# Performance work log

Hardware: AMD Instinct MI355X
Metric: run time of the kernel (lower is better)

## Reference

```python
import math
import jax, jax.numpy as jnp
from jax import lax
import numpy as np

D_MODEL = 1024
BATCH = 8
SEQ = 2048
DEPTH = 1
DEC_BATCH = 128
DEC_SEQ = 8

M_HEADS = 4
M_V = (2 * D_MODEL) // M_HEADS
M_QK = M_V // 2
M_QK_W = M_HEADS * M_QK
M_V_W = M_HEADS * M_V
S_INNER = 2 * D_MODEL
S_HEADDIM = 64
S_HEADS = S_INNER // S_HEADDIM
S_GROUPS = 4
S_HPG = S_HEADS // S_GROUPS
S_STATE = 128
S_CONV_CH = S_INNER + 2 * S_GROUPS * S_STATE
CONV_W = 4
D_FF = 2816
CHUNK = 128
EPS = 1e-6
N_MOD = 9
SPLITS = (M_QK_W, M_QK_W, M_V_W, M_V_W, M_HEADS, M_HEADS, S_INNER, S_CONV_CH, S_HEADS, D_MODEL, D_MODEL)
IN_W = 2 * M_QK_W + 2 * M_V_W + 2 * M_HEADS + S_INNER + S_CONV_CH + S_HEADS + 2 * D_MODEL


def _rmsnorm(x, g):
    x32 = x.astype(jnp.float32)
    y = x32 * lax.rsqrt(jnp.mean(x32 * x32, axis=-1, keepdims=True) + EPS)
    return (y * g.astype(jnp.float32)).astype(x.dtype)


def _modulate(xn, shift, scale):
    return xn * (1.0 + scale[:, None, :]) + shift[:, None, :]


def _swiglu(u, w1, w3, w2):
    return (jax.nn.silu(u @ w1) * (u @ w3)) @ w2


def _split_cols(a):
    idx = np.cumsum(np.array(SPLITS))[:-1].tolist()
    return jnp.split(a, idx, axis=-1)


def _causal_conv(x, buf, w, b):
    T = x.shape[1]
    xp = jnp.concatenate([buf, x], axis=1)
    out = xp[:, 0:T] * w[0]
    for j in range(1, CONV_W):
        out = out + xp[:, j:j + T] * w[j]
    return out + b, xp[:, -(CONV_W - 1):]


def _to_chunks(a, L):
    B, T = a.shape[0], a.shape[1]
    return jnp.moveaxis(a.reshape((B, T // L, L) + a.shape[2:]), 1, 0)


def _from_chunks(a):
    a = jnp.moveaxis(a, 0, 1)
    return a.reshape((a.shape[0], a.shape[1] * a.shape[2]) + a.shape[3:])


def _mlstm(q, k, v, i_pre, f_pre, C0, n0, m0):
    T = q.shape[1]
    L = math.gcd(T, CHUNK)
    f32 = jnp.float32
    q = q.astype(f32)
    k = k.astype(f32) * (M_QK ** -0.5)
    v = v.astype(f32)
    ig = i_pre.astype(f32)
    lf = jax.nn.log_sigmoid(f_pre.astype(f32))
    mask = jnp.tril(jnp.ones((L, L), dtype=bool))[None, :, :, None]

    def step(carry, inp):
        C, n, m = carry
        qc, kc, vc, ic, lfc = inp
        b = jnp.cumsum(lfc, axis=1)
        dmat = jnp.where(mask, b[:, :, None, :] - b[:, None, :, :] + ic[:, None, :, :], -jnp.inf)
        inter = b + m[:, None, :]
        mt = jnp.maximum(inter, jnp.max(dmat, axis=2))
        w_tok = jnp.exp(dmat - mt[:, :, None, :])
        w_st = jnp.exp(inter - mt)
        s = jnp.einsum('bthd,bshd->btsh', qc, kc) * w_tok
        num = jnp.einsum('btsh,bshv->bthv', s, vc) + w_st[..., None] * jnp.einsum('bthd,bhdv->bthv', qc, C)
        den = jnp.sum(s, axis=2) + w_st * jnp.einsum('bthd,bhd->bth', qc, n)
        h = num / jnp.maximum(jnp.abs(den), jnp.exp(-mt))[..., None]
        m_new = mt[:, -1]
        b_last = b[:, -1]
        ws = jnp.exp(b_last[:, None, :] - b + ic - m_new[:, None, :])
        decay = jnp.exp(b_last + m - m_new)
        C_new = decay[..., None, None] * C + jnp.einsum('bsh,bshd,bshv->bhdv', ws, kc, vc)
        n_new = decay[..., None] * n + jnp.einsum('bsh,bshd->bhd', ws, kc)
        return (C_new, n_new, m_new), h

    xs = (_to_chunks(q, L), _to_chunks(k, L), _to_chunks(v, L), _to_chunks(ig, L), _to_chunks(lf, L))
    (C1, n1, m1), h = lax.scan(step, (C0.astype(f32), n0.astype(f32), m0.astype(f32)), xs)
    return _from_chunks(h), C1, n1, m1


def _ssd(x, dt, A, Bm, Cm, h0):
    T = x.shape[1]
    L = math.gcd(T, CHUNK)
    mask = jnp.tril(jnp.ones((L, L), dtype=bool))[None, :, :, None, None]

    def step(h, inp):
        xc, dtc, bc, cc = inp
        cum = jnp.cumsum(dtc * A, axis=1)
        lmat = jnp.exp(jnp.where(mask, cum[:, :, None] - cum[:, None, :], -jnp.inf))
        xdt = xc * dtc[..., None]
        cb = jnp.einsum('btgn,bsgn->btsg', cc, bc)
        y = (jnp.einsum('btsg,btsge,bsgep->btgep', cb, lmat, xdt)
             + jnp.exp(cum)[..., None] * jnp.einsum('btgn,bgepn->btgep', cc, h))
        decay = jnp.exp(cum[:, -1:] - cum)
        h_new = (jnp.exp(cum[:, -1])[..., None, None] * h
                 + jnp.einsum('bsgn,bsge,bsgep->bgepn', bc, decay, xdt))
        return h_new, y

    xs = (_to_chunks(x, L), _to_chunks(dt, L), _to_chunks(Bm, L), _to_chunks(Cm, L))
    h1, y = lax.scan(step, h0, xs)
    return _from_chunks(y), h1


def _layer(x, c, st, p):
    C0, n0, m0, mconv0, ssm0, sconv0 = st
    Bsz, T, _ = x.shape
    f32 = jnp.float32
    mod = jax.nn.silu(c) @ p['ada_w'] + p['ada_b']
    sh1, sc1, g1, sh2, sc2, g2, sh3, sc3, g3 = jnp.split(mod, N_MOD, axis=-1)
    u = _modulate(_rmsnorm(x, p['norm_ff1']), sh1, sc1)
    x = x + 0.5 * g1[:, None, :] * _swiglu(u, p['ff1_w1'], p['ff1_w3'], p['ff1_w2'])
    u = _modulate(_rmsnorm(x, p['norm_mix']), sh2, sc2)
    mq, mk, mv, mo, mi, mf, z, xbc, dtp, ga, gb = _split_cols(u @ p['w_in'])
    qk, mconv1 = _causal_conv(jnp.concatenate([mq, mk], axis=-1), mconv0, p['m_conv_w'], p['m_conv_b'])
    qk = jax.nn.silu(qk)
    q = qk[..., :M_QK_W].reshape(Bsz, T, M_HEADS, M_QK)
    k = qk[..., M_QK_W:].reshape(Bsz, T, M_HEADS, M_QK)
    v = mv.reshape(Bsz, T, M_HEADS, M_V)
    i_pre = mi + p['m_if_b'][:M_HEADS]
    f_pre = mf + p['m_if_b'][M_HEADS:]
    hm, C1, n1, m1 = _mlstm(q, k, v, i_pre, f_pre, C0, n0, m0)
    mu = jnp.mean(hm, axis=-1, keepdims=True)
    var = jnp.mean(jnp.square(hm - mu), axis=-1, keepdims=True)
    hm = (hm - mu) * lax.rsqrt(var + EPS) * p['m_head_g'].astype(f32).reshape(M_HEADS, M_V)
    hm = hm * jax.nn.sigmoid(mo.astype(f32)).reshape(Bsz, T, M_HEADS, M_V)
    ya = hm.reshape(Bsz, T, M_V_W).astype(x.dtype) @ p['w_pa']
    xbc, sconv1 = _causal_conv(xbc, sconv0, p['s_conv_w'], p['s_conv_b'])
    xbc = jax.nn.silu(xbc).astype(f32)
    xs = xbc[..., :S_INNER].reshape(Bsz, T, S_GROUPS, S_HPG, S_HEADDIM)
    Bm = xbc[..., S_INNER:S_INNER + S_GROUPS * S_STATE].reshape(Bsz, T, S_GROUPS, S_STATE)
    Cm = xbc[..., S_INNER + S_GROUPS * S_STATE:].reshape(Bsz, T, S_GROUPS, S_STATE)
    dt = jax.nn.softplus((dtp + p['s_dt_bias']).astype(f32)).reshape(Bsz, T, S_GROUPS, S_HPG)
    A = -jnp.exp(p['s_A_log'].astype(f32)).reshape(S_GROUPS, S_HPG)
    h0 = ssm0.astype(f32).reshape(Bsz, S_GROUPS, S_HPG, S_HEADDIM, S_STATE)
    ys, h1 = _ssd(xs, dt, A, Bm, Cm, h0)
    ys = ys + p['s_D'].astype(f32).reshape(S_GROUPS, S_HPG)[..., None] * xs
    gated = ys.reshape(Bsz, T, S_INNER) * jax.nn.silu(z.astype(f32))
    gg = gated.reshape(Bsz, T, S_GROUPS, S_INNER // S_GROUPS)
    gg = gg * lax.rsqrt(jnp.mean(gg * gg, axis=-1, keepdims=True) + EPS)
    gated = gg.reshape(Bsz, T, S_INNER) * p['s_norm_g'].astype(f32)
    yb = gated.astype(x.dtype) @ p['w_pb']
    ssm1 = h1.reshape(Bsz, S_HEADS, S_HEADDIM, S_STATE)
    merged = jax.nn.sigmoid(ga) * ya + jax.nn.sigmoid(gb) * yb
    x = x + g2[:, None, :] * (merged @ p['w_out'])
    u = _modulate(_rmsnorm(x, p['norm_ff2']), sh3, sc3)
    x = x + 0.5 * g3[:, None, :] * _swiglu(u, p['ff2_w1'], p['ff2_w3'], p['ff2_w2'])
    return x, (C1, n1, m1, mconv1, ssm1, sconv1)


def setup_inputs(seed: int = 0) -> dict:
    key = jax.random.key(seed)
    ks = iter(jax.random.split(key, 48))
    f32 = jnp.float32

    def nrm(shape, scale):
        return jax.random.normal(next(ks), shape, f32) * scale

    def gain(shape):
        return 1.0 + nrm(shape, 0.05)

    D = D_MODEL
    dt0 = jnp.exp(jax.random.uniform(next(ks), (DEPTH, S_HEADS), f32, math.log(1e-3), math.log(1e-1)))
    f_bias = jnp.linspace(3.0, 6.0, M_HEADS, dtype=f32)[None, :] + nrm((DEPTH, M_HEADS), 0.1)
    return {
        'x_prompt': nrm((BATCH, SEQ, D), 1.0),
        'x_sample': nrm((DEC_BATCH, DEC_SEQ, D), 1.0),
        'c_prompt': nrm((BATCH, D), 1.0),
        'c_sample': nrm((DEC_BATCH, D), 1.0),
        'state_mlstm_C': nrm((DEPTH, DEC_BATCH, M_HEADS, M_QK, M_V), M_QK ** -0.5),
        'state_mlstm_n': nrm((DEPTH, DEC_BATCH, M_HEADS, M_QK), M_QK ** -0.5),
        'state_mlstm_m': nrm((DEPTH, DEC_BATCH, M_HEADS), 0.5),
        'state_mlstm_conv': nrm((DEPTH, DEC_BATCH, CONV_W - 1, 2 * M_QK_W), 1.0),
        'state_ssm': nrm((DEPTH, DEC_BATCH, S_HEADS, S_HEADDIM, S_STATE), 0.1),
        'state_ssm_conv': nrm((DEPTH, DEC_BATCH, CONV_W - 1, S_CONV_CH), 1.0),
        'ada_w': nrm((DEPTH, D, N_MOD * D), 0.5 * D ** -0.5),
        'ada_b': nrm((DEPTH, N_MOD * D), 0.02),
        'norm_ff1': gain((DEPTH, D)),
        'ff1_w1': nrm((DEPTH, D, D_FF), D ** -0.5),
        'ff1_w3': nrm((DEPTH, D, D_FF), D ** -0.5),
        'ff1_w2': nrm((DEPTH, D_FF, D), D_FF ** -0.5),
        'norm_mix': gain((DEPTH, D)),
        'w_in': nrm((DEPTH, D, IN_W), D ** -0.5),
        'm_conv_w': nrm((DEPTH, CONV_W, 2 * M_QK_W), CONV_W ** -0.5),
        'm_conv_b': nrm((DEPTH, 2 * M_QK_W), 0.02),
        'm_if_b': jnp.concatenate([nrm((DEPTH, M_HEADS), 0.1), f_bias], axis=-1),
        'm_head_g': gain((DEPTH, M_V_W)),
        'w_pa': nrm((DEPTH, M_V_W, D), M_V_W ** -0.5),
        's_conv_w': nrm((DEPTH, CONV_W, S_CONV_CH), CONV_W ** -0.5),
        's_conv_b': nrm((DEPTH, S_CONV_CH), 0.02),
        's_dt_bias': dt0 + jnp.log(-jnp.expm1(-dt0)),
        's_A_log': jnp.log(jax.random.uniform(next(ks), (DEPTH, S_HEADS), f32, 1.0, 16.0)),
        's_D': 1.0 + nrm((DEPTH, S_HEADS), 0.1),
        's_norm_g': gain((DEPTH, S_INNER)),
        'w_pb': nrm((DEPTH, S_INNER, D), S_INNER ** -0.5),
        'w_out': nrm((DEPTH, D, D), D ** -0.5),
        'norm_ff2': gain((DEPTH, D)),
        'ff2_w1': nrm((DEPTH, D, D_FF), D ** -0.5),
        'ff2_w3': nrm((DEPTH, D, D_FF), D ** -0.5),
        'ff2_w2': nrm((DEPTH, D_FF, D), D_FF ** -0.5),
        'final_norm': gain((D,)),
    }


def reference(x_prompt, x_sample, c_prompt, c_sample, state_mlstm_C, state_mlstm_n, state_mlstm_m,
              state_mlstm_conv, state_ssm, state_ssm_conv, ada_w, ada_b, norm_ff1, ff1_w1, ff1_w3,
              ff1_w2, norm_mix, w_in, m_conv_w, m_conv_b, m_if_b, m_head_g, w_pa, s_conv_w, s_conv_b,
              s_dt_bias, s_A_log, s_D, s_norm_g, w_pb, w_out, norm_ff2, ff2_w1, ff2_w3, ff2_w2,
# ... rest of the reference not shown
```

## Files before the change

kernel.hip:

```cpp
#include <hip/hip_runtime.h>
#include <hip/hip_cooperative_groups.h>
#include <cstdio>
#include <cstdint>
namespace cg = cooperative_groups;

#ifndef MK_LAUNCH_PER_PHASE
#define MK_LAUNCH_PER_PHASE 0
#endif

constexpr int DM = 1024, SEQ = 2048, NBP = 8, NBS = 128, TS = 8;
constexpr int MP = NBP * SEQ, MS = NBS * TS, MT = MP + MS, NBID = NBP + NBS;
constexpr int DFF = 2816, NMOD = 9 * DM;
constexpr int ZP = 13568;
constexpr int ZQ = 0, ZK = 1024, ZV = 2048, ZO = 4096, ZZ = 6144, ZX = 8192, ZGA = 11264, ZGB = 12288, ZG = 13312;
constexpr float EPS = 1e-6f;
constexpr int NTHREADS = 512;

constexpr size_t MiB = 1u << 20;
constexpr size_t WS_CTL = 0;
constexpr size_t WS_WUP1 = 1 * MiB;
constexpr size_t WS_WDN1 = WS_WUP1 + 11 * MiB;
constexpr size_t WS_WUP2 = WS_WDN1 + 6 * MiB;
constexpr size_t WS_WDN2 = WS_WUP2 + 11 * MiB;
constexpr size_t WS_WIN = WS_WDN2 + 6 * MiB;
// ... 275 lines not shown
                  asm volatile("" ::: "memory"); } }
        __syncthreads();
        const int r32 = wid * 32 + (lane & 31); float* slot = XS_ + (size_t)(u.pm * BM + r32) * 16;
        if (lane < 32) { const f32x4 pp = *(const LAS f32x4*)(P + r32 * 4); __hip_atomic_store(slot + u.pn, (pp[0] + pp[1]) + (pp[2] + pp[3]), __ATOMIC_RELAXED, __HIP_MEMORY_SCOPE_AGENT); }
        asm volatile("s_waitcnt vmcnt(0)" ::: "memory");
        if (lane == 0) __hip_atomic_fetch_add(cnt_ + 64 * u.pm, 1u, __ATOMIC_RELAXED, __HIP_MEMORY_SCOPE_AGENT);
        if (wid == 0) panel_wait(cnt_ + 64 * u.pm, 32u);
        asm volatile("s_waitcnt vmcnt(0) lgkmcnt(0)" ::: "memory");
        __syncthreads();
        if (lane < 32) { float tot = 0.f;
#pragma unroll
            for (int t = 0; t < 4; ++t) tot += __hip_atomic_load(slot + t, __ATOMIC_RELAXED, __HIP_MEMORY_SCOPE_AGENT);
            S[r32] = 1.0f / sqrtf(tot * (1.0f / DM) + EPS); }
        __syncthreads();
        f32x4 fac[2][2], shv[2][2];
#pragma unroll
        for (int bj = 0; bj < 2; ++bj)
#pragma unroll
            for (int n = 0; n < 2; ++n) { const int c = col0 + bj * HALF + n * 4; fac[bj][n] = *(const f32x4*)(gw_ + c);
                if constexpr (!FINAL) { fac[bj][n] = fac[bj][n] * (1.0f + *(const f32x4*)(scmod_ + (size_t)b * NMOD + c)); shv[bj][n] = *(const f32x4*)(shmod_ + (size_t)b * NMOD + c); } }
#pragma unroll
        for (int ai = 0; ai < 2; ++ai)
#pragma unroll
            for (int m = 0; m < 4; ++m) { const int rt = rowt + ai * HALF + m * 16; const size_t off = (size_t)(u.pm * BM + rt) * DM + col0; const float r = S[rt];
#pragma unroll
                for (int bj = 0; bj < 2; ++bj) { const f32x4 x0 = acc[ai][bj][m][0], x1 = acc[ai][bj][m][1]; const int o = bj * HALF;
                    if constexpr (FINAL) { *(f32x4*)(Yout_ + off + o) = x0 * r * fac[bj][0]; *(f32x4*)(Yout_ + off + o + 4) = x1 * r * fac[bj][1]; }
                    else { *(f32x4*)(Xout_ + off + o) = x0; *(f32x4*)(Xout_ + off + o + 4) = x1;
                        const f32x4 y0 = x0 * r * fac[bj][0] + shv[bj][0], y1 = x1 * r * fac[bj][1] + shv[bj][1];
                        if (pad_) *(u32x2*)((unsigned char*)Uout_ + off + o) = (u32x2){pack4_fp8(y0[0], y0[1], y0[2], y0[3], F8_SA), pack4_fp8(y1[0], y1[1], y1[2], y1[3], F8_SA)};
                        else { const u32x2 w0 = pack4(y0), w1 = pack4(y1); *(u32x4*)(Uout_ + off + o) = (u32x4){w0.x, w0.y, w1.x, w1.y}; } } } }
    }
};
struct EpiZin {
    static constexpr bool PERM = true, AFTER_DRAIN = false;
    bf16_t* Z; float* gates;
    __device__ __forceinline__ void operator()(const f32x4 (&acc)[2][2][4][2], const Unit& u, int wr, int wc, int fr, int fq) const {
        const int row0 = u.pm * BM + wr * 64 + fr;
        {
            const int col0 = u.pn * BM + wc * 32 + 8 * fq;
#pragma unroll
            for (int ai = 0; ai < 2; ++ai)
#pragma unroll
                for (int m = 0; m < 4; ++m) { bf16_t* rp = Z + (size_t)(row0 + ai * HALF + m * 16) * ZP + col0;
#pragma unroll
                    for (int bj = 0; bj < 2; ++bj) { const f32x4 v0 = acc[ai][bj][m][0], v1 = acc[ai][bj][m][1];
                        u32x4 w; w.x = cvt_pk_bf16(v0[0], v0[1]); w.y = cvt_pk_bf16(v0[2], v0[3]); w.z = cvt_pk_bf16(v1[0], v1[1]); w.w = cvt_pk_bf16(v1[2], v1[3]);
                        *(u32x4*)(rp + bj * HALF) = w; } }
        }
    }
};
struct EpiMerge {
    static constexpr bool PERM = true, AFTER_DRAIN = false;
    const bf16_t* Z; float* tmp; bf16_t* U;
    __device__ __forceinline__ void operator()(const f32x4 (&acc)[2][2][4][2], const Unit& u, int wr, int wc, int fr, int fq) const {
        const int row0 = u.pm * BM + wr * 64 + fr, col0 = u.pn * BM + wc * 32 + 8 * fq;
        const int zoff = u.w ? ZGB : ZGA;
#pragma unroll
        for (int ai = 0; ai < 2; ++ai)
#pragma unroll
            for (int m = 0; m < 4; ++m) { const int row = row0 + ai * HALF + m * 16;
#pragma unroll
                for (int bj = 0; bj < 2; ++bj) { const int c = col0 + bj * HALF;
                    const u32x4 gz = *(const u32x4*)(Z + (size_t)row * ZP + zoff + c);
                    f32x4 s0, s1; s0[0] = sigmoidf_(bflo(gz.x)); s0[1] = sigmoidf_(bfhi(gz.x)); s0[2] = sigmoidf_(bflo(gz.y)); s0[3] = sigmoidf_(bfhi(gz.y));
                    s1[0] = sigmoidf_(bflo(gz.z)); s1[1] = sigmoidf_(bfhi(gz.z)); s1[2] = sigmoidf_(bflo(gz.w)); s1[3] = sigmoidf_(bfhi(gz.w));
                    f32x4 v0 = s0 * acc[ai][bj][m][0], v1 = s1 * acc[ai][bj][m][1];
                    u32x4* up = (u32x4*)(U + (size_t)row * DM + c);
                    if (u.w != 0) { const u32x4 pv = *up; v0[0] += bflo(pv.x); v0[1] += bfhi(pv.x); v0[2] += bflo(pv.y); v0[3] += bfhi(pv.y); v1[0] += bflo(pv.z); v1[1] += bfhi(pv.z); v1[2] += bflo(pv.w); v1[3] += bfhi(pv.w); }
                    u32x4 w; w.x = cvt_pk_bf16(v0[0], v0[1]); w.y = cvt_pk_bf16(v0[2], v0[3]); w.z = cvt_pk_bf16(v1[0], v1[1]); w.w = cvt_pk_bf16(v1[2], v1[3]);
                    *up = w; } }
    }
};
}


struct Frame {
    LAS unsigned char* lds;
    int tid, lane, wave, G, bx;
    float* out; unsigned char* ws;
};
constexpr int PTAB_OFF = 147072;
__device__ __forceinline__ const float* pin_ld(const Frame& F, const int k) {
    const volatile LAS unsigned* T = (const volatile LAS unsigned*)(F.lds + PTAB_OFF);
    const unsigned lo = (unsigned)__builtin_amdgcn_readfirstlane((int)T[2 * k]), hi = (unsigned)__builtin_amdgcn_readfirstlane((int)T[2 * k + 1]);
    return (const float*)(((uint64_t)hi << 32) | (uint64_t)lo);
}
#define PIN(k) pin_ld(F, (k))

template <int KTOT, bool FOA, bool FOB>
__device__ __forceinline__ void small_gemm_partials(LAS unsigned char* lds, const bf16_t* A, const bf16_t* Bt, int wave, int lane) {
    const int fr = lane & 15, fq = lane >> 4; constexpr int NKS = KTOT / 256; const int T0 = wave * NKS;
    const bf16_t* ap = A + (size_t)fr * KTOT + 8 * fq; const bf16_t* bp = Bt + (size_t)fr * KTOT + 8 * fq;
    f32x4 acc[4][4];
#pragma unroll
    for (int i = 0; i < 4; ++i)
#pragma unroll
        for (int j = 0; j < 4; ++j) acc[i][j] = (f32x4){0.f, 0.f, 0.f, 0.f};
    bf16x8 a[4][4], b[4][4];
#define SG_LOAD(slot, t) do { const int T_ = T0 + (t), ko_ = 32 * T_; _Pragma("unroll") for (int i = 0; i < 4; ++i) { \
        if constexpr (FOA) a[slot][i] = *(const bf16x8*)(A + ((size_t)(i * (KTOT / 32) + T_)) * 512 + 8 * lane); else a[slot][i] = *(const bf16x8*)(ap + (size_t)(16 * i) * KTOT + ko_); \
        if constexpr (FOB) b[slot][i] = *(const bf16x8*)(Bt + ((size_t)(i * (KTOT / 32) + T_)) * 512 + 8 * lane); else b[slot][i] = *(const bf16x8*)(bp + (size_t)(16 * i) * KTOT + ko_); } } while (0)
#pragma unroll
    for (int t = 0; t < 4 && t < NKS; ++t) SG_LOAD(t, t);
    __builtin_amdgcn_sched_barrier(0);
#pragma unroll
    for (int t = 0; t < NKS; ++t) {
#pragma unroll
        for (int tn = 0; tn < 4; ++tn)
#pragma unroll
            for (int tm = 0; tm < 4; ++tm) acc[tn][tm] = __builtin_amdgcn_mfma_f32_16x16x32_bf16(b[t & 3][tn], a[t & 3][tm], acc[tn][tm], 0, 0, 0);
        __builtin_amdgcn_sched_barrier(0);
        if (t + 4 < NKS) { SG_LOAD(t & 3, t + 4); __builtin_amdgcn_sched_barrier(0); } }
#undef SG_LOAD
    LAS f32x4* PART = (LAS f32x4*)lds;
#pragma unroll
    for (int tn = 0; tn < 4; ++tn)
#pragma unroll
        for (int tm = 0; tm < 4; ++tm) PART[(wave * 16 + tn * 4 + tm) * 64 + lane] = acc[tn][tm];
}
__device__ __forceinline__ f32x4 small_gemm_sum(LAS unsigned char* lds, int tid, int j) {
    const LAS f32x4* PART = (const LAS f32x4*)lds; const int tile = 8 * j + (tid >> 6), ln = tid & 63; f32x4 sum = PART[tile * 64 + ln];
#pragma unroll
    for (int wv = 1; wv < 8; ++wv) sum += PART[(wv * 16 + tile) * 64 + ln];
// ... 132 lines not shown
            XB_SPIN(xb_ld(&bar[XB_XGEN(b.x)]) == gen, bar);
            __builtin_amdgcn_fence(__ATOMIC_ACQUIRE, "agent");
            asm volatile("s_waitcnt vmcnt(0)" ::: "memory");
        }
    }
    __syncthreads();
}


template <class SrcFn>
__device__ __forceinline__ void transpose_item(const SrcFn& src, int K, bf16_t* WT, LAS float* scr, int item, int lane, int nblk, bf16_t* WF = nullptr, int fo_row0 = 0) {
    const int kb = item / nblk, nb = item % nblk, k0 = 64 * kb, n0 = 32 * nb;
    const size_t stride = (size_t)src.stride(); const float* colp = src(n0 + (lane & 31));
    float tv[32];
#pragma unroll
    for (int i = 0; i < 32; ++i) { const int kk = 2 * i + (lane >> 5); tv[i] = colp ? colp[(size_t)(k0 + kk) * stride] : 0.f; }
#pragma unroll
    for (int i = 0; i < 32; ++i) { const int kk = 2 * i + (lane >> 5); scr[kk * 33 + (lane & 31)] = tv[i]; }
    asm volatile("s_waitcnt lgkmcnt(0)" ::: "memory");
    const int c = lane & 7;
#pragma unroll
    for (int j = 0; j < 4; ++j) { const int n = (lane >> 3) + 8 * j; const LAS float* s = scr + (8 * c) * 33 + n;
        if constexpr (SrcFn::F8) *(u32x2*)((unsigned char*)WT + (size_t)(n0 + n) * K + k0 + 8 * c) = (u32x2){pack4_fp8(s[0 * 33], s[1 * 33], s[2 * 33], s[3 * 33], F8_SW), pack4_fp8(s[4 * 33], s[5 * 33], s[6 * 33], s[7 * 33], F8_SW)};
        if constexpr (SrcFn::F8) { if (WF == nullptr) continue; }
        u32x4 o; o.x = cvt_pk_bf16(s[0 * 33], s[1 * 33]); o.y = cvt_pk_bf16(s[2 * 33], s[3 * 33]); o.z = cvt_pk_bf16(s[4 * 33], s[5 * 33]); o.w = cvt_pk_bf16(s[6 * 33], s[7 * 33]);
        if constexpr (!SrcFn::F8) *(u32x4*)(WT + (size_t)(n0 + n) * K + k0 + 8 * c) = o;
        if (WF != nullptr && n0 >= fo_row0) *(u32x4*)(WF + fo_index(n0 + n - fo_row0, k0 + 8 * c, K)) = o; }
    asm volatile("s_waitcnt lgkmcnt(0)" ::: "memory");
}
struct SrcPlain { static constexpr bool F8 = false; const float* W; int N; __device__ __forceinline__ int stride() const { return N; } __device__ __forceinline__ const float* operator()(int n) const { return W + n; } };
struct SrcPlain8 { static constexpr bool F8 = true; const float* W; int N; __device__ __forceinline__ int stride() const { return N; } __device__ __forceinline__ const float* operator()(int n) const { return W + n; } };
struct SrcUp { static constexpr bool F8 = true; const float* W1; const float* W3; __device__ __forceinline__ int stride() const { return DFF; } __device__ __forceinline__ const float* operator()(int n) const { const int T = n >> 8, i = n & 255; const uintptr_t a = (uintptr_t)W1, b = (uintptr_t)W3, msk = (uintptr_t)0 - (uintptr_t)(i >> 7);
        return (const float*)((a & ~msk) | (b & msk)) + 128 * T + (i & 127); } };
struct SrcWin { static constexpr bool F8 = false; const float* W; __device__ __forceinline__ int stride() const { return 13352; } __device__ __forceinline__ const float* operator()(int r) const { int o;
        if (r < 6144) o = r; else if (r < 8192) o = 6152 + (r - 6144); else if (r < 11264) o = 8200 + (r - 8192); else if (r < 13312) o = 11304 + (r - 11264);
        else if (r < 13320) o = 6144 + (r - 13312); else if (r < 13352) o = 11272 + (r - 13320); else return nullptr;
        return W + o; } };

template <int PPART>
__device__ __forceinline__ void phase_prep(Frame& F, const Params& p) {
    LAS float* scr = (LAS float*)(F.lds + F.wave * 16384);
    const int gw = (PPART == 0 ? F.bx : F.bx - 192) * 8 + F.wave, NGW = (PPART == 0 ? F.G : 64) * 8;
    bf16_t* wup1 = (bf16_t*)(F.ws + WS_WUP1); bf16_t* wdn1 = (bf16_t*)(F.ws + WS_WDN1); bf16_t* wup2 = (bf16_t*)(F.ws + WS_WUP2); bf16_t* wdn2 = (bf16_t*)(F.ws + WS_WDN2);
    bf16_t* win = (bf16_t*)(F.ws + WS_WIN); bf16_t* wpa = (bf16_t*)(F.ws + WS_WPA); bf16_t* wpb = (bf16_t*)(F.ws + WS_WPB); bf16_t* wout = (bf16_t*)(F.ws + WS_WOUT);
    constexpr int I_UP = (DM / 64) * (2 * DFF / 32), I_DN = (DFF / 64) * (DM / 32), I_IN = (DM / 64) * (ZP / 32), I_P = (2048 / 64) * (DM / 32), I_O = (DM / 64) * (DM / 32);
    constexpr int NITEMS = 2 * I_UP + 2 * I_DN + I_IN + 2 * I_P + I_O;
    for (int it = (PPART == 0 ? 0 : I_UP) + gw; it < (PPART == 0 ? I_UP : NITEMS); it += NGW) {
        int r = it;
        if (r < I_UP) { transpose_item(SrcUp{PIN(13), PIN(14)}, DM, wup1, scr, r, F.lane, 2 * DFF / 32); continue; } r -= I_UP;
        if (r < I_UP) { transpose_item(SrcUp{PIN(32), PIN(33)}, DM, wup2, scr, r, F.lane, 2 * DFF / 32); continue; } r -= I_UP;
        if (r < I_DN) { transpose_item(SrcPlain8{PIN(15), DM}, DFF, wdn1, scr, r, F.lane, DM / 32, (bf16_t*)(F.ws + WS_FDN1)); continue; } r -= I_DN;
        if (r < I_DN) { transpose_item(SrcPlain8{PIN(34), DM}, DFF, wdn2, scr, r, F.lane, DM / 32, (bf16_t*)(F.ws + WS_FDN2)); continue; } r -= I_DN;
        if (r < I_IN) { transpose_item(SrcWin{PIN(17)}, DM, win, scr, r, F.lane, ZP / 32, (bf16_t*)(F.ws + WS_FG), ZG); continue; } r -= I_IN;
        if (r < I_P) { transpose_item(SrcPlain{PIN(22), DM}, 2048, wpa, scr, r, F.lane, DM / 32, (bf16_t*)(F.ws + WS_FPA)); continue; } r -= I_P;
        if (r < I_P) { transpose_item(SrcPlain{PIN(29), DM}, 2048, wpb, scr, r, F.lane, DM / 32, (bf16_t*)(F.ws + WS_FPB)); continue; } r -= I_P;
        transpose_item(SrcPlain{PIN(30), DM}, DM, wout, scr, r, F.lane, DM / 32, (bf16_t*)(F.ws + WS_FOUT));
    }
    __syncthreads();
}
__device__ __forceinline__ void phase_silu_c(Frame& F, const Params& p) {
    const int ch = F.bx * NTHREADS + F.tid;
    if (ch < 144 * 128) { const int r = ch >> 7, k = 8 * (ch & 127); float x[8];
        if (r < NBID) { const float* cr = (r < NBP ? PIN(2) + (size_t)r * DM : PIN(3) + (size_t)(r - NBP) * DM) + k; const f32x4 c0 = *(const f32x4*)cr, c1 = *(const f32x4*)(cr + 4);
#pragma unroll
            for (int e = 0; e < 4; ++e) { x[e] = siluf_(c0[e]); x[4 + e] = siluf_(c1[e]); } }
        else {
#pragma unroll
            for (int e = 0; e < 8; ++e) x[e] = 0.f; }
        *(u32x4*)((bf16_t*)(F.ws + WS_SC) + fo_index(r, k, DM)) = pack8(x, 1.0f); }
}
__device__ __forceinline__ void phase_adaln(Frame& F, const Params& p) {
    const float* ada_w = PIN(10); const float* ada_b = PIN(11); float* mod = (float*)(F.ws + WS_MOD); const bf16_t* SCF = (const bf16_t*)(F.ws + WS_SC);
    LAS f32x4* PART = (LAS f32x4*)F.lds;
    const int lane = F.lane, w = F.wave, fr = lane & 15, fq = lane >> 4;
    const int t0 = F.bx < 64 ? 3 * F.bx : 192 + 2 * (F.bx - 64), nT = F.bx < 64 ? 3 : 2;
    f32x4 acc[3][9];
#pragma unroll
    for (int t = 0; t < 3; ++t)
#pragma unroll
        for (int rt = 0; rt < 9; ++rt) acc[t][rt] = (f32x4){0.f, 0.f, 0.f, 0.f};
#pragma unroll 1
    for (int ks = 0; ks < 4; ++ks) {
        const int k0 = 128 * w + 32 * ks + 8 * fq, kb = 4 * w + ks;
        bf16x8 af[9];
#pragma unroll
        for (int rt = 0; rt < 9; ++rt) af[rt] = *(const bf16x8*)(SCF + ((size_t)(rt * (DM / 32) + kb)) * 512 + 8 * lane);
#pragma unroll
        for (int t = 0; t < 3; ++t) if (t < nT) {
            float wv[8];
#pragma unroll
            for (int j = 0; j < 8; ++j) wv[j] = ada_w[(size_t)(k0 + j) * NMOD + 16 * (t0 + t) + fr];
            bf16x8 bfr; { const u32x4 tt = pack8(wv, 1.0f); bfr = __builtin_bit_cast(bf16x8, tt); }
#pragma unroll
            for (int rt = 0; rt < 9; ++rt) acc[t][rt] = __builtin_amdgcn_mfma_f32_16x16x32_bf16(af[rt], bfr, acc[t][rt], 0, 0, 0); }
    }
#pragma unroll
    for (int t = 0; t < 3; ++t) if (t < nT) {
        __syncthreads();
#pragma unroll
        for (int rt = 0; rt < 9; ++rt) PART[(w * 9 + rt) * 64 + lane] = acc[t][rt];
        __syncthreads();
        for (int idx = F.tid; idx < 9 * 64; idx += NTHREADS) { const int rt = idx >> 6, ln = idx & 63; f32x4 sum = PART[rt * 64 + ln];
#pragma unroll
            for (int ww = 1; ww < 8; ++ww) sum += PART[(ww * 9 + rt) * 64 + ln];
            const int n = 16 * (t0 + t) + (ln & 15); const float bv = ada_b[n];
#pragma unroll
            for (int r = 0; r < 4; ++r) { const int row = 16 * rt + 4 * (ln >> 4) + r; if (row < NBID) mod[(size_t)row * NMOD + n] = sum[r] + bv; } } }
}

// ... 486 lines not shown
              for (int j = 0; j < 8; ++j) hn[j] = eall * hh[j];
#pragma unroll
              for (int s = 0; s < 8; ++s) { const float xw = s < 4 ? xw0[s & 3] : xw1[s & 3]; float y = 0.f;
#pragma unroll
                  for (int j = 0; j < 8; ++j) { hn[j] += xw * Bn[s][j]; y += Cn[s][j] * hh[j]; }
                  yp[s] = y; }
              f32x4 o0 = {hn[0], hn[1], hn[2], hn[3]}, o1 = {hn[4], hn[5], hn[6], hn[7]};
              __builtin_nontemporal_store(o0, (f32x4*)(hout + (size_t)row * 128)); __builtin_nontemporal_store(o1, (f32x4*)(hout + (size_t)row * 128 + 4));
#pragma unroll
              for (int s = 0; s < 8; ++s) { float y = yp[s]; y += __shfl_xor(y, 1); y += __shfl_xor(y, 2); y += __shfl_xor(y, 4); y += __shfl_xor(y, 8); yp[s] = y; }
              if (n8 == 0) { *(LAS f32x4*)(YP + row * 8) = (f32x4){yp[0], yp[1], yp[2], yp[3]}; *(LAS f32x4*)(YP + row * 8 + 4) = (f32x4){yp[4], yp[5], yp[6], yp[7]}; } }
      } }
    __syncthreads();
    { const int row = tid, el = row >> 6, pp = row & 63, e = g * 8 + el; const float De = PIN(27)[e];
#pragma unroll
      for (int t = 0; t < 8; ++t) { const float cumt = SC2[el * 32 + t]; float y = SC2[el * 32 + 24 + t] * YP[row * 8 + t];
#pragma unroll
          for (int s = 0; s < 8; ++s) if (s <= t) y += CB[t * 8 + s] * expf(cumt - SC2[el * 32 + s]) * XDt[row * 8 + s];
          y += De * XF[t * 512 + row];
          YS[(size_t)(m0 + t) * 2048 + e * 64 + pp] = (bf16_t)(cvt_pk_bf16(y, 0.f) & 0xffffu); } }
}

#ifndef IT_MASK
#define IT_MASK 15
#endif
__device__ __forceinline__ void phase_mixer(Frame& F, const Params& p, const int itm = IT_MASK) {
    if (itm & 1) { for (int it = F.bx; it < 256; it += F.G) { const int x = it & 7, j = it >> 3, pair = x * 4 + (j >> 3); mlstm_prompt_item(F, p, pair >> 2, pair & 3, j & 7); } }
    if (itm & 2) { for (int it = F.bx; it < 256; it += F.G) { const int x = it & 7, j = it >> 3, grp = x * 4 + (j >> 3); ssd_prompt_item(F, p, grp >> 2, (grp & 3) * 8 + (j & 7)); } }
    if (itm & 4) { for (int it = F.bx; it < 4 * (NBS - NS_EARLY); it += F.G) mlstm_sample_item(F, p, NS_EARLY + (it >> 2), it & 3); }
    if (itm & 8) { for (int it = F.bx; it < 4 * (NBS - NS_EARLY); it += F.G) ssd_sample_item(F, p, NS_EARLY + (it >> 2), it & 3); }
}

__device__ __forceinline__ void phase_finish(Frame& F, const Params& p) {
    const bf16_t* Z = (const bf16_t*)(F.ws + WS_ZIN); const bf16_t* NUM = (const bf16_t*)(F.ws + WS_NUM); const bf16_t* YS = (const bf16_t*)(F.ws + WS_YS);
    const float* DEN = (const float*)(F.ws + WS_DEN); bf16_t* HA = (bf16_t*)(F.ws + WS_HA); bf16_t* HB = (bf16_t*)(F.ws + WS_HB);
    const float* hg = PIN(21); const float* sg = PIN(28);
    const int gwv = F.bx * 8 + F.wave, NGW = F.G * 8, lane = F.lane;
    for (int m = gwv; m < MT; m += NGW) {
#pragma unroll
        for (int h = 0; h < 4; ++h) {
            float x[8], o[8], gz[8]; unpack8(*(const u32x4*)(NUM + (size_t)m * 2048 + h * 512 + 8 * lane), x);
            float s = 0.f;
#pragma unroll
            for (int e = 0; e < 8; ++e) s += x[e];
            const float mu = wave_sum(s) * (1.0f / 512.0f); float q = 0.f;
#pragma unroll
            for (int e = 0; e < 8; ++e) { x[e] -= mu; q += x[e] * x[e]; }
            const float var = wave_sum(q) * (1.0f / 512.0f), Dv = DEN[(size_t)m * 4 + h];
            const float rs = 1.0f / sqrtf(var + EPS * Dv * Dv);
            unpack8(*(const u32x4*)(Z + (size_t)m * ZP + ZO + h * 512 + 8 * lane), gz);
            const f32x4 g0 = *(const f32x4*)(hg + h * 512 + 8 * lane), g1 = *(const f32x4*)(hg + h * 512 + 8 * lane + 4);
#pragma unroll
            for (int e = 0; e < 8; ++e) o[e] = x[e] * rs * (e < 4 ? g0[e & 3] : g1[e & 3]) * sigmoidf_(gz[e]);
            *(u32x4*)(m < MP ? HA + (size_t)m * 2048 + h * 512 + 8 * lane : HA + (size_t)MP * 2048 + fo_index(m - MP, h * 512 + 8 * lane, 2048)) = pack8(o, 1.0f);
        }
#pragma unroll
        for (int gq = 0; gq < 4; ++gq) {
            float y[8], zz[8]; unpack8(*(const u32x4*)(YS + (size_t)m * 2048 + gq * 512 + 8 * lane), y); unpack8(*(const u32x4*)(Z + (size_t)m * ZP + ZZ + gq * 512 + 8 * lane), zz);
            float q = 0.f;
#pragma unroll
            for (int e = 0; e < 8; ++e) { y[e] *= siluf_(zz[e]); q += y[e] * y[e]; }
            const float rs = 1.0f / sqrtf(wave_sum(q) * (1.0f / 512.0f) + EPS);
            const f32x4 g0 = *(const f32x4*)(sg + gq * 512 + 8 * lane), g1 = *(const f32x4*)(sg + gq * 512 + 8 * lane + 4);
#pragma unroll
            for (int e = 0; e < 8; ++e) y[e] = y[e] * rs * (e < 4 ? g0[e & 3] : g1[e & 3]);
            *(u32x4*)(m < MP ? HB + (size_t)m * 2048 + gq * 512 + 8 * lane : HB + (size_t)MP * 2048 + fo_index(m - MP, gq * 512 + 8 * lane, 2048)) = pack8(y, 1.0f);
        }
    }
    const int gt = F.bx * NTHREADS + F.tid, NGT = F.G * NTHREADS;
    constexpr int N1 = NBP * 3 * 2048, N2 = NBS * 3 * 2048, N3 = NBP * 3 * 3072, N4 = NBS * 3 * 3072;
    for (int i = gt; i < N1 + N2 + N3 + N4; i += NGT) {
        int j = i;
        if (j < N1) { const int b = j / 6144, r = (j / 2048) % 3, ch = j % 2048; F.out[O_PMC + j] = bf2f(Z[(size_t)(b * SEQ + SEQ - 3 + r) * ZP + ch]); continue; } j -= N1;
        if (j < N2) { const int b = j / 6144, r = (j / 2048) % 3, ch = j % 2048; F.out[O_SMC + j] = bf2f(Z[(size_t)(MP + b * TS + TS - 3 + r) * ZP + ch]); continue; } j -= N2;
        if (j < N3) { const int b = j / 9216, r = (j / 3072) % 3, ch = j % 3072; F.out[O_PSC + j] = bf2f(Z[(size_t)(b * SEQ + SEQ - 3 + r) * ZP + ZX + ch]); continue; } j -= N3;
        { const int b = j / 9216, r = (j / 3072) % 3, ch = j % 3072; F.out[O_SSC + j] = bf2f(Z[(size_t)(MP + b * TS + TS - 3 + r) * ZP + ZX + ch]); }
    }
}


#ifndef STAG_LEVELS
#define STAG_LEVELS 8
#endif
#ifndef STAG_SLEEP
#define STAG_SLEEP 16
#endif
__device__ __forceinline__ void stagger_start(const Frame& F) { const int sl = (F.bx >> 3) & (STAG_LEVELS - 1); for (int q = 0; q < sl; ++q) __builtin_amdgcn_s_sleep(STAG_SLEEP); }

constexpr int LDS_BYTES = 147456;
constexpr int NPHASE = 15;

__global__ void __launch_bounds__(NTHREADS, 2) fwd_kernel(Params p) {
    extern __shared__ __attribute__((aligned(16))) unsigned char lds_raw[];
    Frame F;
    F.lds = (LAS unsigned char*)lds_raw;
    F.tid = threadIdx.x; F.lane = F.tid & 63; F.wave = __builtin_amdgcn_readfirstlane(F.tid >> 6);
    F.G = gridDim.x; F.bx = blockIdx.x;
    F.out = p.out; F.ws = p.ws;
    unsigned char* ws = p.ws;
    bf16_t* U = (bf16_t*)(ws + WS_U); bf16_t* H = (bf16_t*)(ws + WS_H); float* X1 = (float*)(ws + WS_X1);
    bf16_t* ZIN = (bf16_t*)(ws + WS_ZIN); float* GATES = (float*)(ws + WS_GATES); float* MOD = (float*)(ws + WS_MOD);
    const int lo = p.ph_lo, hi = p.ph_hi;
#ifndef PH_MASK
#define PH_MASK 0xfffff
#endif
#define IN(k) (((PH_MASK >> (k)) & 1) && lo <= (k) && (k) < hi)
#ifndef DUP_MASK
#define DUP_MASK 0
#endif
#define DUP(k) ((DUP_MASK >> (k)) & 1)
    volatile LAS unsigned* MISC = (volatile LAS unsigned*)(F.lds + LDS_BYTES - 64);
    if (F.tid < 16) MISC[F.tid] = 0u;
    if (F.tid == 0) { volatile LAS unsigned* T = (volatile LAS unsigned*)(F.lds + PTAB_OFF);
#pragma unroll
        for (int k = 0; k < 36; ++k) { const uint64_t a = (uint64_t)p.in[k]; T[2 * k] = (unsigned)a; T[2 * k + 1] = (unsigned)(a >> 32); } }
    __syncthreads();
    XcdBarrier bar; bar.bar = (unsigned*)(ws + WS_CTL); bar.x = 0; bar.st = nullptr;
    if (hi - lo > 1) bar = xcd_barrier_post((unsigned*)(ws + WS_CTL), MISC);
#define SEAM(k) do { if (IN(k) && IN((k) + 1)) { xcd_barrier(bar); } } while (0)

    if (IN(0)) { phase_silu_c(F, p); phase_prep<0>(F, p); if (hi - lo > 1) xcd_barrier(bar); phase_adaln(F, p); } SEAM(0);
    if (IN(1)) { phase_norm_mod(F, PIN(0), PIN(1), PIN(12), 0 * DM, 1 * DM, U); if (DUP(1)) phase_norm_mod(F, PIN(0), PIN(1), PIN(12), 0 * DM, 1 * DM, U); } SEAM(1);
    if (IN(2)) { pg8::Gemm g{U, U, (const bf16_t*)(ws + WS_WUP1), (const bf16_t*)(ws + WS_WUP1), DM / 2}; pg8::Order S;
        if (F.bx < 192) { stagger_start(F); S.init_from(MT, 2 * DFF, 192, F.bx, 0, 1344); } else { phase_prep<1>(F, p); S.init_from(MT, 2 * DFF, 64, F.bx - 192, 1344, 1496); }
        pg8::EpiSwiGLU E{H, F8_INV}; pg8::gemm_phase<pg8::EpiSwiGLU, true, pg8::Order, true>(F.lds, g, S, E); } SEAM(2);
    float* XS = (float*)(ws + WS_XS); unsigned* CNT = (unsigned*)(ws + WS_CTL) + CW_CNT; bf16_t* U2 = (bf16_t*)(ws + WS_U2);
    if (IN(3)) { stagger_start(F); pg8::Gemm g{H, H, (const bf16_t*)(ws + WS_WDN1), (const bf16_t*)(ws + WS_WDN1), DFF / 2}; pg8::Order S; S.init(MP, DM, F.G, F.bx, 0);
        pg8::EpiResidNorm<false> E{PIN(0), X1, MOD + 2 * DM, PIN(16), MOD + 3 * DM, MOD + 4 * DM, U, nullptr, XS, CNT, 0.5f * F8_INV, 0}; pg8::gemm_phase<pg8::EpiResidNorm<false>, true, pg8::Order, true>(F.lds, g, S, E);
        small_phase_resid_norm<DFF, false>(F, H, (const bf16_t*)(ws + WS_FDN1), PIN(1), X1, MOD + 2 * DM, 0.5f, PIN(16), MOD + 3 * DM, MOD + 4 * DM, U, nullptr, XS, CNT); } SEAM(3);
    if (IN(5)) {
        const pg8::Gemm g{U, U, (const bf16_t*)(ws + WS_WIN), (const bf16_t*)(ws + WS_WIN), DM}; const pg8::EpiZin E{ZIN, GATES};
        { stagger_start(F); const pg8::OrderSample S{F.bx}; pg8::gemm_phase<pg8::EpiZin, true, pg8::OrderSample>(F.lds, g, S, E); }
        if (F.bx >= 208 && F.bx < 224) small_gates_tile(F, U, (const bf16_t*)(ws + WS_FG), GATES, MP / 64 + (F.bx - 208));
        if (F.bx >= 224) { for (int k = 0; k < 4; ++k) small_gates_tile(F, U, (const bf16_t*)(ws + WS_FG), GATES, 4 * (F.bx - 224) + k); }
        xcd_barrier(bar);
        if (F.bx >= 192) {
            const int s0 = F.bx - 192;
            for (int k = F.wave; k < 10; k += 8) conv_item(F, p, 5120 + 10 * s0 + k);
            asm volatile("s_waitcnt vmcnt(0)" ::: "memory"); __syncthreads(); __builtin_amdgcn_fence(__ATOMIC_ACQUIRE, "agent");
#pragma unroll 1
            for (int k = 0; k < 4; ++k) mlstm_sample_item(F, p, s0, k);
#pragma unroll 1
            for (int k = 0; k < 4; ++k) ssd_sample_item(F, p, s0, k);
            for (int k = 0; k < 2; ++k) small_gates_tile(F, U, (const bf16_t*)(ws + WS_FG), GATES, 128 + 2 * s0 + k);
        } else stagger_start(F);
        __syncthreads();
        { const pg8::OrderPrompt S{F.bx}; pg8::gemm_phase<pg8::EpiZin, true, pg8::OrderPrompt>(F.lds, g, S, E); }
        } SEAM(5);
    if (IN(6)) { phase_conv(F, p); if (DUP(6)) phase_conv(F, p); } SEAM(6);
    #ifndef DUP_IT
#define DUP_IT 15
#endif
    if (IN(7)) { phase_mixer(F, p, p.itm); } SEAM(7);
    if (IN(8)) { phase_finish(F, p); if (DUP(8)) phase_finish(F, p); } SEAM(8);
    if (IN(9)) { stagger_start(F); pg8::Gemm g{(const bf16_t*)(ws + WS_HA), (const bf16_t*)(ws + WS_HB), (const bf16_t*)(ws + WS_WPA), (const bf16_t*)(ws + WS_WPB), 2048}; pg8::Order S; S.init(MP, DM, F.G, F.bx, 1);
        pg8::EpiMerge E{ZIN, (float*)(ws + WS_TMP), U}; pg8::gemm_phase(F.lds, g, S, E);
        small_phase_merge(F, (const bf16_t*)(ws + WS_HA), (const bf16_t*)(ws + WS_HB), (const bf16_t*)(ws + WS_FPA), (const bf16_t*)(ws + WS_FPB), ZIN, U); } SEAM(9);
    if (IN(10)) { stagger_start(F); pg8::Gemm g{U, U, (const bf16_t*)(ws + WS_WOUT), (const bf16_t*)(ws + WS_WOUT), DM}; pg8::Order S; S.init(MP, DM, F.G, F.bx, 0);
        pg8::EpiResidNorm<false> E{X1, X1, MOD + 5 * DM, PIN(31), MOD + 6 * DM, MOD + 7 * DM, U2, nullptr, XS + (size_t)MT * 16, CNT + CNT_STRIDE, 1.0f, 1}; pg8::gemm_phase(F.lds, g, S, E);
        small_phase_resid_norm<DM, false>(F, U, (const bf16_t*)(ws + WS_FOUT), X1 + (size_t)MP * DM, X1, MOD + 5 * DM, 1.0f, PIN(31), MOD + 6 * DM, MOD + 7 * DM, U2, nullptr, XS + (size_t)MT * 16, CNT + CNT_STRIDE); } SEAM(10);
    if (IN(12)) { stagger_start(F); pg8::Gemm g{U2, U2, (const bf16_t*)(ws + WS_WUP2), (const bf16_t*)(ws + WS_WUP2), DM / 2}; pg8::Order S; S.init(MT, 2 * DFF, F.G, F.bx, 0);
        pg8::EpiSwiGLU E{H, F8_INV}; pg8::gemm_phase<pg8::EpiSwiGLU, true, pg8::Order, true>(F.lds, g, S, E); } SEAM(12);
    if (IN(13)) { stagger_start(F); pg8::Gemm g{H, H, (const bf16_t*)(ws + WS_WDN2), (const bf16_t*)(ws + WS_WDN2), DFF / 2}; pg8::Order S; S.init(MP, DM, F.G, F.bx, 0);
        pg8::EpiResidNorm<true> E{X1, nullptr, MOD + 8 * DM, PIN(35), nullptr, nullptr, nullptr, p.out, XS + (size_t)2 * MT * 16, CNT + 2 * CNT_STRIDE, 0.5f * F8_INV, 0}; pg8::gemm_phase<pg8::EpiResidNorm<true>, true, pg8::Order, true>(F.lds, g, S, E);
        small_phase_resid_norm<DFF, true>(F, H, (const bf16_t*)(ws + WS_FDN2), X1 + (size_t)MP * DM, nullptr, MOD + 8 * DM, 0.5f, PIN(35), nullptr, nullptr, nullptr, p.out, XS + (size_t)2 * MT * 16, CNT + 2 * CNT_STRIDE); }
#undef IN
#undef SEAM
}

extern "C" void kernel_launch(void* const* d_in, const int* in_sizes, int n_in, void* d_out, int out_size, void* d_ws, size_t ws_size, hipStream_t stream) {
    static int grid = 0;
    if (grid == 0) {
        if (n_in != 36 || ws_size < WS_END) { fprintf(stderr, "kernel_launch: expected 36 inputs and >= %zu bytes of workspace (got %d, %zu)\n", (size_t)WS_END, n_in, ws_size); grid = -1; return; }
        int dev = 0, cus = 0, per_cu = 0;
        hipGetDevice(&dev); hipDeviceGetAttribute(&cus, hipDeviceAttributeMultiprocessorCount, dev);
        hipFuncSetAttribute((const void*)fwd_kernel, hipFuncAttributeMaxDynamicSharedMemorySize, LDS_BYTES);
        hipOccupancyMaxActiveBlocksPerMultiprocessor(&per_cu, (const void*)fwd_kernel, NTHREADS, LDS_BYTES);
        if (per_cu < 1) { fprintf(stderr, "kernel_launch: occupancy query says %d blocks per CU\n", per_cu); grid = -1; return; }
        grid = cus;
        if (grid != 256) { fprintf(stderr, "kernel_launch: the fused-norm GEMM epilogues need exactly 256 workgroups (one 256x256 tile each); this device has %d CUs\n", cus); grid = -1; return; }
    }
    if (grid < 0) return;
    Params p{};
    for (int i = 0; i < 36; ++i) p.in[i] = (const float*)d_in[i];
    p.out = (float*)d_out; p.ws = (unsigned char*)d_ws; p.itm = 15;
#if MK_LAUNCH_PER_PHASE
    for (int ph = 0; ph < NPHASE; ++ph) { p.ph_lo = ph; p.ph_hi = ph + 1; hipLaunchKernelGGL(fwd_kernel, dim3(grid), dim3(NTHREADS), LDS_BYTES, stream, p); }
#else
    p.ph_lo = 0; p.ph_hi = NPHASE;
    if (hipMemsetAsync((char*)d_ws + WS_CTL, 0, 98304, stream) != hipSuccess) { fprintf(stderr, "kernel_launch: memset of the barrier words failed\n"); return; }
    void* args[] = {&p};
    hipError_t e = hipLaunchCooperativeKernel((const void*)fwd_kernel, dim3(grid), dim3(NTHREADS), args, LDS_BYTES, stream);
    if (e != hipSuccess) fprintf(stderr, "cooperative launch failed: %s (grid %d)\n", hipGetErrorString(e), grid);
#ifdef PROBE_PH
    for (int r = 0; r < PROBE_REPS; ++r) { Params q = p; q.ph_lo = PROBE_PH; q.ph_hi = PROBE_PH + 1; q.itm = PROBE_ITM; hipLaunchKernelGGL(fwd_kernel, dim3(grid), dim3(NTHREADS), LDS_BYTES, stream, q); }
#endif
#endif
}
```

Measured before the change: 1.740 ms.

## Run merge and output projection GEMMs in FP8 instead of BF16

Switches the prompt-path merge projections (mLSTM/SSD heads into D_MODEL) and the output projection to the FP8 GEMM path. The mixer finish now writes FP8 activations for the prompt rows, the weights are transposed with the FP8 source loader, and the merge epilogue keeps its first partial in a bf16 scratch buffer before writing the gated sum as FP8. The aim is to halve operand bytes and use faster FP8 matrix instructions for these two large GEMMs. In exchange it accepts lower precision and adds an extra scratch round-trip for the partial sum.

New measurement: 1.679 ms. 1.04x faster.

```diff
diff --git a/kernel.hip b/kernel.hip
--- a/kernel.hip
+++ b/kernel.hip
@@ -351,10 +351,10 @@
 };
 struct EpiMerge {
     static constexpr bool PERM = true, AFTER_DRAIN = false;
-    const bf16_t* Z; float* tmp; bf16_t* U;
+    const bf16_t* Z; float* tmp; bf16_t* U; float inv;
     __device__ __forceinline__ void operator()(const f32x4 (&acc)[2][2][4][2], const Unit& u, int wr, int wc, int fr, int fq) const {
         const int row0 = u.pm * BM + wr * 64 + fr, col0 = u.pn * BM + wc * 32 + 8 * fq;
-        const int zoff = u.w ? ZGB : ZGA;
+        const int zoff = u.w ? ZGB : ZGA; const float inv_ = inv; bf16_t* const part = (bf16_t*)tmp;
 #pragma unroll
         for (int ai = 0; ai < 2; ++ai)
 #pragma unroll
@@ -364,11 +364,11 @@
                     const u32x4 gz = *(const u32x4*)(Z + (size_t)row * ZP + zoff + c);
                     f32x4 s0, s1; s0[0] = sigmoidf_(bflo(gz.x)); s0[1] = sigmoidf_(bfhi(gz.x)); s0[2] = sigmoidf_(bflo(gz.y)); s0[3] = sigmoidf_(bfhi(gz.y));
                     s1[0] = sigmoidf_(bflo(gz.z)); s1[1] = sigmoidf_(bfhi(gz.z)); s1[2] = sigmoidf_(bflo(gz.w)); s1[3] = sigmoidf_(bfhi(gz.w));
-                    f32x4 v0 = s0 * acc[ai][bj][m][0], v1 = s1 * acc[ai][bj][m][1];
-                    u32x4* up = (u32x4*)(U + (size_t)row * DM + c);
-                    if (u.w != 0) { const u32x4 pv = *up; v0[0] += bflo(pv.x); v0[1] += bfhi(pv.x); v0[2] += bflo(pv.y); v0[3] += bfhi(pv.y); v1[0] += bflo(pv.z); v1[1] += bfhi(pv.z); v1[2] += bflo(pv.w); v1[3] += bfhi(pv.w); }
-                    u32x4 w; w.x = cvt_pk_bf16(v0[0], v0[1]); w.y = cvt_pk_bf16(v0[2], v0[3]); w.z = cvt_pk_bf16(v1[0], v1[1]); w.w = cvt_pk_bf16(v1[2], v1[3]);
-                    *up = w; } }
+                    f32x4 v0 = s0 * (acc[ai][bj][m][0] * inv_), v1 = s1 * (acc[ai][bj][m][1] * inv_);
+                    u32x4* pp = (u32x4*)(part + (size_t)row * DM + c);
+                    if (u.w == 0) { u32x4 w; w.x = cvt_pk_bf16(v0[0], v0[1]); w.y = cvt_pk_bf16(v0[2], v0[3]); w.z = cvt_pk_bf16(v1[0], v1[1]); w.w = cvt_pk_bf16(v1[2], v1[3]); *pp = w; }
+                    else { const u32x4 pv = *pp; v0[0] += bflo(pv.x); v0[1] += bfhi(pv.x); v0[2] += bflo(pv.y); v0[3] += bfhi(pv.y); v1[0] += bflo(pv.z); v1[1] += bfhi(pv.z); v1[2] += bflo(pv.w); v1[3] += bfhi(pv.w);
+                        *(u32x2*)((unsigned char*)U + (size_t)row * DM + c) = (u32x2){pack4_fp8(v0[0], v0[1], v0[2], v0[3], F8_SA), pack4_fp8(v1[0], v1[1], v1[2], v1[3], F8_SA)}; } } }
     }
 };
 }
@@ -607,9 +607,9 @@
         if (r < I_DN) { transpose_item(SrcPlain8{PIN(15), DM}, DFF, wdn1, scr, r, F.lane, DM / 32, (bf16_t*)(F.ws + WS_FDN1)); continue; } r -= I_DN;
         if (r < I_DN) { transpose_item(SrcPlain8{PIN(34), DM}, DFF, wdn2, scr, r, F.lane, DM / 32, (bf16_t*)(F.ws + WS_FDN2)); continue; } r -= I_DN;
         if (r < I_IN) { transpose_item(SrcWin{PIN(17)}, DM, win, scr, r, F.lane, ZP / 32, (bf16_t*)(F.ws + WS_FG), ZG); continue; } r -= I_IN;
-        if (r < I_P) { transpose_item(SrcPlain{PIN(22), DM}, 2048, wpa, scr, r, F.lane, DM / 32, (bf16_t*)(F.ws + WS_FPA)); continue; } r -= I_P;
-        if (r < I_P) { transpose_item(SrcPlain{PIN(29), DM}, 2048, wpb, scr, r, F.lane, DM / 32, (bf16_t*)(F.ws + WS_FPB)); continue; } r -= I_P;
-        transpose_item(SrcPlain{PIN(30), DM}, DM, wout, scr, r, F.lane, DM / 32, (bf16_t*)(F.ws + WS_FOUT));
+        if (r < I_P) { transpose_item(SrcPlain8{PIN(22), DM}, 2048, wpa, scr, r, F.lane, DM / 32, (bf16_t*)(F.ws + WS_FPA)); continue; } r -= I_P;
+        if (r < I_P) { transpose_item(SrcPlain8{PIN(29), DM}, 2048, wpb, scr, r, F.lane, DM / 32, (bf16_t*)(F.ws + WS_FPB)); continue; } r -= I_P;
+        transpose_item(SrcPlain8{PIN(30), DM}, DM, wout, scr, r, F.lane, DM / 32, (bf16_t*)(F.ws + WS_FOUT));
     }
     __syncthreads();
 }
@@ -1202,7 +1202,8 @@
             const f32x4 g0 = *(const f32x4*)(hg + h * 512 + 8 * lane), g1 = *(const f32x4*)(hg + h * 512 + 8 * lane + 4);
 #pragma unroll
             for (int e = 0; e < 8; ++e) o[e] = x[e] * rs * (e < 4 ? g0[e & 3] : g1[e & 3]) * sigmoidf_(gz[e]);
-            *(u32x4*)(m < MP ? HA + (size_t)m * 2048 + h * 512 + 8 * lane : HA + (size_t)MP * 2048 + fo_index(m - MP, h * 512 + 8 * lane, 2048)) = pack8(o, 1.0f);
+            if (m < MP) *(u32x2*)((unsigned char*)HA + (size_t)m * 2048 + h * 512 + 8 * lane) = (u32x2){pack4_fp8(o[0], o[1], o[2], o[3], F8_SA), pack4_fp8(o[4], o[5], o[6], o[7], F8_SA)};
+            else *(u32x4*)(HA + (size_t)MP * 2048 + fo_index(m - MP, h * 512 + 8 * lane, 2048)) = pack8(o, 1.0f);
         }
 #pragma unroll
         for (int gq = 0; gq < 4; ++gq) {
@@ -1214,7 +1215,8 @@
             const f32x4 g0 = *(const f32x4*)(sg + gq * 512 + 8 * lane), g1 = *(const f32x4*)(sg + gq * 512 + 8 * lane + 4);
 #pragma unroll
             for (int e = 0; e < 8; ++e) y[e] = y[e] * rs * (e < 4 ? g0[e & 3] : g1[e & 3]);
-            *(u32x4*)(m < MP ? HB + (size_t)m * 2048 + gq * 512 + 8 * lane : HB + (size_t)MP * 2048 + fo_index(m - MP, gq * 512 + 8 * lane, 2048)) = pack8(y, 1.0f);
+            if (m < MP) *(u32x2*)((unsigned char*)HB + (size_t)m * 2048 + gq * 512 + 8 * lane) = (u32x2){pack4_fp8(y[0], y[1], y[2], y[3], F8_SA), pack4_fp8(y[4], y[5], y[6], y[7], F8_SA)};
+            else *(u32x4*)(HB + (size_t)MP * 2048 + fo_index(m - MP, gq * 512 + 8 * lane, 2048)) = pack8(y, 1.0f);
         }
     }
     const int gt = F.bx * NTHREADS + F.tid, NGT = F.G * NTHREADS;
@@ -1303,11 +1305,11 @@
 #endif
     if (IN(7)) { phase_mixer(F, p, p.itm); } SEAM(7);
     if (IN(8)) { phase_finish(F, p); if (DUP(8)) phase_finish(F, p); } SEAM(8);
-    if (IN(9)) { stagger_start(F); pg8::Gemm g{(const bf16_t*)(ws + WS_HA), (const bf16_t*)(ws + WS_HB), (const bf16_t*)(ws + WS_WPA), (const bf16_t*)(ws + WS_WPB), 2048}; pg8::Order S; S.init(MP, DM, F.G, F.bx, 1);
-        pg8::EpiMerge E{ZIN, (float*)(ws + WS_TMP), U}; pg8::gemm_phase(F.lds, g, S, E);
+    if (IN(9)) { stagger_start(F); pg8::Gemm g{(const bf16_t*)(ws + WS_HA), (const bf16_t*)(ws + WS_HB), (const bf16_t*)(ws + WS_WPA), (const bf16_t*)(ws + WS_WPB), 2048 / 2}; pg8::Order S; S.init(MP, DM, F.G, F.bx, 1);
+        pg8::EpiMerge E{ZIN, (float*)(ws + WS_TMP), U, F8_INV}; pg8::gemm_phase<pg8::EpiMerge, true, pg8::Order, true>(F.lds, g, S, E);
         small_phase_merge(F, (const bf16_t*)(ws + WS_HA), (const bf16_t*)(ws + WS_HB), (const bf16_t*)(ws + WS_FPA), (const bf16_t*)(ws + WS_FPB), ZIN, U); } SEAM(9);
-    if (IN(10)) { stagger_start(F); pg8::Gemm g{U, U, (const bf16_t*)(ws + WS_WOUT), (const bf16_t*)(ws + WS_WOUT), DM}; pg8::Order S; S.init(MP, DM, F.G, F.bx, 0);
-        pg8::EpiResidNorm<false> E{X1, X1, MOD + 5 * DM, PIN(31), MOD + 6 * DM, MOD + 7 * DM, U2, nullptr, XS + (size_t)MT * 16, CNT + CNT_STRIDE, 1.0f, 1}; pg8::gemm_phase(F.lds, g, S, E);
+    if (IN(10)) { stagger_start(F); pg8::Gemm g{U, U, (const bf16_t*)(ws + WS_WOUT), (const bf16_t*)(ws + WS_WOUT), DM / 2}; pg8::Order S; S.init(MP, DM, F.G, F.bx, 0);
+        pg8::EpiResidNorm<false> E{X1, X1, MOD + 5 * DM, PIN(31), MOD + 6 * DM, MOD + 7 * DM, U2, nullptr, XS + (size_t)MT * 16, CNT + CNT_STRIDE, 1.0f * F8_INV, 1}; pg8::gemm_phase<pg8::EpiResidNorm<false>, true, pg8::Order, true>(F.lds, g, S, E);
         small_phase_resid_norm<DM, false>(F, U, (const bf16_t*)(ws + WS_FOUT), X1 + (size_t)MP * DM, X1, MOD + 5 * DM, 1.0f, PIN(31), MOD + 6 * DM, MOD + 7 * DM, U2, nullptr, XS + (size_t)MT * 16, CNT + CNT_STRIDE); } SEAM(10);
     if (IN(12)) { stagger_start(F); pg8::Gemm g{U2, U2, (const bf16_t*)(ws + WS_WUP2), (const bf16_t*)(ws + WS_WUP2), DM / 2}; pg8::Order S; S.init(MT, 2 * DFF, F.G, F.bx, 0);
         pg8::EpiSwiGLU E{H, F8_INV}; pg8::gemm_phase<pg8::EpiSwiGLU, true, pg8::Order, true>(F.lds, g, S, E); } SEAM(12);
```
